# Performance work log

Measured on AMD Instinct MI355X. Metric: run time of the kernel, lower is better.

## Reference

```python
import math
import jax, jax.numpy as jnp
from jax import lax

D_MODEL = 2048
BATCH = 4
SEQ = 2048
DEPTH = 4

GDN_HEADS = 8
GDN_HEAD_DIM = 128
GDN_WIDTH = GDN_HEADS * GDN_HEAD_DIM
GDN_CONV = 4
GDN_CHUNK = 64
RWKV_HEAD_DIM = 64
RWKV_HEADS = 16
RWKV_WIDTH = RWKV_HEADS * RWKV_HEAD_DIM
RWKV_DECAY_LORA = 96
RWKV_ICLR_LORA = 96
RWKV_SHIFT_COLS = 3 * RWKV_WIDTH + RWKV_DECAY_LORA + RWKV_ICLR_LORA
RWKV_LN_EPS = 64e-5
S5_GROUP = 16
S5_WIDTH = 1024
S5_GROUPS = S5_WIDTH // S5_GROUP
S5_STATE = 64
N_BRANCH = 3
BRANCH_WIDTH = 1024
NORM_EPS = 1e-6

SPLIT_SIZES = (3 * GDN_WIDTH, GDN_WIDTH, GDN_HEADS, GDN_HEADS,
               RWKV_SHIFT_COLS, RWKV_WIDTH,
               S5_WIDTH, S5_WIDTH,
               N_BRANCH * D_MODEL)
IN_COLS = sum(SPLIT_SIZES)


def _split_cols(t, sizes):
    out, start = [], 0
    for s in sizes:
        out.append(t[..., start:start + s])
        start += s
    return out


def rms_norm(x, w, eps=NORM_EPS):
    xf = x.astype(jnp.float32)
    y = xf * lax.rsqrt(jnp.mean(xf * xf, axis=-1, keepdims=True) + eps)
    return (y * w.astype(jnp.float32)).astype(x.dtype)


def l2_normalize(x, eps=1e-6):
    return x * lax.rsqrt(jnp.sum(x * x, axis=-1, keepdims=True) + eps)


def causal_depthwise_conv(x, w):
    k_width, ch = w.shape
    return lax.conv_general_dilated(x, w[:, None, :].astype(x.dtype), window_strides=(1,),
                                    padding=[(k_width - 1, 0)],
                                    dimension_numbers=('NWC', 'WIO', 'NWC'),
                                    feature_group_count=ch)


def _to_chunks(t, n):
    bsz, _, h = t.shape[:3]
    t = t.reshape((bsz, n, GDN_CHUNK, h) + t.shape[3:])
    return t.transpose((1, 0, 3, 2) + tuple(range(4, t.ndim)))


def gated_delta_rule_chunked(q, k, v, beta, g):
    bsz, seq, h, dk = q.shape
    dv = v.shape[-1]
    n = seq // GDN_CHUNK
    q, k, v, beta, g = (_to_chunks(t, n) for t in (q, k, v, beta, g))
    g_cum = jnp.cumsum(g, axis=-1)
    idx = jnp.arange(GDN_CHUNK)
    strict = idx[:, None] > idx[None, :]
    incl = idx[:, None] >= idx[None, :]
    diff = g_cum[..., :, None] - g_cum[..., None, :]
    decay_strict = jnp.exp(jnp.where(strict, diff, -jnp.inf))
    decay_incl = jnp.exp(jnp.where(incl, diff, -jnp.inf))
    k_beta = k * beta[..., None]
    lower = jnp.einsum('nbhcd,nbhsd->nbhcs', k_beta, k) * decay_strict
    eye = jnp.eye(GDN_CHUNK, dtype=q.dtype)
    t_mat = lax.linalg.triangular_solve(eye + lower, jnp.broadcast_to(eye, lower.shape),
                                        left_side=True, lower=True)
    u = jnp.einsum('nbhcs,nbhse->nbhce', t_mat, v * beta[..., None])
    w = jnp.einsum('nbhcs,nbhsd->nbhcd', t_mat, k_beta * jnp.exp(g_cum)[..., None])
    attn = jnp.einsum('nbhcd,nbhsd->nbhcs', q, k) * decay_incl
    q_dec = q * jnp.exp(g_cum)[..., None]
    g_last = g_cum[..., -1]
    k_dec = k * jnp.exp(g_last[..., None] - g_cum)[..., None]

    def step(state, xs):
        q_i, k_i, u_i, w_i, a_i, gl_i = xs
        v_new = u_i - jnp.einsum('bhcd,bhde->bhce', w_i, state)
        o_i = (jnp.einsum('bhcd,bhde->bhce', q_i, state)
               + jnp.einsum('bhcs,bhse->bhce', a_i, v_new))
        state = state * jnp.exp(gl_i)[..., None, None] + jnp.einsum('bhcd,bhce->bhde', k_i, v_new)
        return state, o_i

    s0 = jnp.zeros((bsz, h, dk, dv), jnp.float32)
    _, o = lax.scan(step, s0, (q_dec, k_dec, u, w, attn, g_last))
    return o.transpose(1, 0, 3, 2, 4).reshape(bsz, seq, h, dv)


def gdn_branch(qkv, z, b_logit, a_logit, conv_w, a_log, dt_bias, norm_w):
    bsz, seq, _ = qkv.shape
    qkv = jax.nn.silu(causal_depthwise_conv(qkv, conv_w)).astype(jnp.float32)
    q, k, v = jnp.split(qkv, 3, axis=-1)
    hs = (bsz, seq, GDN_HEADS, GDN_HEAD_DIM)
    q = l2_normalize(q.reshape(hs)) * (GDN_HEAD_DIM ** -0.5)
    k = l2_normalize(k.reshape(hs))
    v = v.reshape(hs)
    beta = jax.nn.sigmoid(b_logit.astype(jnp.float32))
    g = -jnp.exp(a_log.astype(jnp.float32)) * jax.nn.softplus(
        a_logit.astype(jnp.float32) + dt_bias.astype(jnp.float32))
    o = gated_delta_rule_chunked(q, k, v, beta, g)
    o = rms_norm(o, norm_w) * jax.nn.silu(z.astype(jnp.float32).reshape(hs))
    return o.reshape(bsz, seq, GDN_WIDTH)


def rwkv7_scan(r, w, k, v, kk, a):
    bsz, seq, h, n = r.shape

    def step(state, xs):
        r_t, w_t, k_t, v_t, kk_t, a_t = xs
        sa = jnp.einsum('bhvk,bhk->bhv', state, -kk_t)
        state = (state * w_t[:, :, None, :] + sa[..., None] * (kk_t * a_t)[:, :, None, :]
                 + v_t[..., None] * k_t[:, :, None, :])
        return state, jnp.einsum('bhvk,bhk->bhv', state, r_t)

    xs = tuple(t.transpose(1, 0, 2, 3) for t in (r, w, k, v, kk, a))
    s0 = jnp.zeros((bsz, h, n, n), jnp.float32)
    _, y = lax.scan(step, s0, xs)
    return y.transpose(1, 0, 2, 3)


def rwkv7_branch(feat, z, mu, w0, w_up, a0, a_up, k_k, k_a, r_k, lnx_w, lnx_b):
    bsz, seq, _ = feat.shape
    f32 = jnp.float32
    feat = feat.astype(f32)
    prev = jnp.pad(feat[:, :-1], ((0, 0), (1, 0), (0, 0)))
    feat = feat + (prev - feat) * mu.astype(f32)
    r, k, v, wl, al = _split_cols(feat, (RWKV_WIDTH,) * 3 + (RWKV_DECAY_LORA, RWKV_ICLR_LORA))
    w_pre = w0.astype(f32) + jnp.tanh(wl) @ w_up.astype(f32)
    decay = jnp.exp(-jnp.exp(-jax.nn.softplus(-w_pre) - 0.5))
    a = jax.nn.sigmoid(a0.astype(f32) + al @ a_up.astype(f32))
    hs = (bsz, seq, RWKV_HEADS, RWKV_HEAD_DIM)
    kk = l2_normalize((k * k_k.astype(f32)).reshape(hs))
    k = k * (1.0 + (a - 1.0) * k_a.astype(f32))
    r, k, v, a, decay = (t.reshape(hs) for t in (r, k, v, a, decay))
    y = rwkv7_scan(r, decay, k, v, kk, a)
    mean = jnp.mean(y, axis=-1, keepdims=True)
    var = jnp.mean(jnp.square(y - mean), axis=-1, keepdims=True)
    y = ((y - mean) * lax.rsqrt(var + RWKV_LN_EPS) * lnx_w.astype(f32).reshape(RWKV_HEADS, RWKV_HEAD_DIM)
         + lnx_b.astype(f32).reshape(RWKV_HEADS, RWKV_HEAD_DIM))
    y = y + jnp.sum(r * k * r_k.astype(f32), axis=-1, keepdims=True) * v
    y = y * jax.nn.silu(z.astype(f32).reshape(hs))
    return y.reshape(bsz, seq, RWKV_WIDTH)


def s5_branch(u, z, a_re, a_im, log_dt, b_re, b_im, c_re, c_im, d_skip, glu_w, glu_b):
    bsz, seq, _ = u.shape
    f32 = jnp.float32
    u = u.astype(f32)
    ug = u.reshape(bsz, seq, S5_GROUPS, S5_GROUP)
    a_re, a_im, b_re, b_im, c_re, c_im = (t.astype(f32) for t in (a_re, a_im, b_re, b_im, c_re, c_im))
    dt = jnp.exp(log_dt.astype(f32))[:, None]
    mag = jnp.exp(a_re * dt)
    ab_re, ab_im = mag * jnp.cos(a_im * dt), mag * jnp.sin(a_im * dt)
    den = a_re * a_re + a_im * a_im
    coef_re = ((ab_re - 1.0) * a_re + ab_im * a_im) / den
    coef_im = (ab_im * a_re - (ab_re - 1.0) * a_im) / den
    bb_re = coef_re[..., None] * b_re - coef_im[..., None] * b_im
    bb_im = coef_re[..., None] * b_im + coef_im[..., None] * b_re
    bu_re = jnp.einsum('gpc,blgc->blgp', bb_re, ug)
    bu_im = jnp.einsum('gpc,blgc->blgp', bb_im, ug)
    shp = (1, seq, S5_GROUPS, S5_STATE)
    a_re_t = jnp.broadcast_to(ab_re, shp)
    a_im_t = jnp.broadcast_to(ab_im, shp)

    def combine(e1, e2):
        a1r, a1i, b1r, b1i = e1
        a2r, a2i, b2r, b2i = e2
        return (a1r * a2r - a1i * a2i, a1r * a2i + a1i * a2r,
                a2r * b1r - a2i * b1i + b2r, a2r * b1i + a2i * b1r + b2i)

    _, _, s_re, s_im = lax.associative_scan(combine, (a_re_t, a_im_t, bu_re, bu_im), axis=1)
    y = jnp.einsum('gcp,blgp->blgc', c_re, s_re) - jnp.einsum('gcp,blgp->blgc', c_im, s_im)
    y = y.reshape(bsz, seq, S5_WIDTH) + d_skip.astype(f32) * u
    y = jax.nn.gelu(y)
    y = y * jax.nn.sigmoid(y @ glu_w.astype(f32) + glu_b.astype(f32))
    return y * jax.nn.silu(z.astype(f32))


def setup_inputs(seed: int = 0) -> dict:
    key = jax.random.key(seed)
    ks = iter(jax.random.split(key, 40))
    f32 = jnp.float32

    def nrm(shape, s):
        return s * jax.random.normal(next(ks), shape, f32)

    def unif(shape, lo, hi):
        return jax.random.uniform(next(ks), shape, f32, lo, hi)

    gdn_dt = jnp.exp(unif((DEPTH, GDN_HEADS), math.log(1e-3), math.log(1e-1)))
    return {
        "x": nrm((BATCH, SEQ, D_MODEL), 1.0),
        "norm_w": 1.0 + nrm((DEPTH, D_MODEL), 0.02),
        "w_in": nrm((DEPTH, D_MODEL, IN_COLS), D_MODEL ** -0.5),
        "gdn_conv_w": nrm((DEPTH, GDN_CONV, 3 * GDN_WIDTH), GDN_CONV ** -0.5),
        "gdn_a_log": jnp.log(unif((DEPTH, GDN_HEADS), 1.0, 16.0)),
        "gdn_dt_bias": jnp.log(jnp.expm1(gdn_dt)),
        "gdn_norm_w": 1.0 + nrm((DEPTH, GDN_HEAD_DIM), 0.02),
        "rwkv_mu": unif((DEPTH, RWKV_SHIFT_COLS), 0.0, 1.0),
        "rwkv_w0": unif((DEPTH, RWKV_WIDTH), -6.5, -1.5),
        "rwkv_w_up": nrm((DEPTH, RWKV_DECAY_LORA, RWKV_WIDTH), 0.5 * RWKV_DECAY_LORA ** -0.5),
        "rwkv_a0": nrm((DEPTH, RWKV_WIDTH), 0.1),
        "rwkv_a_up": nrm((DEPTH, RWKV_ICLR_LORA, RWKV_WIDTH), 0.5 * RWKV_ICLR_LORA ** -0.5),
        "rwkv_k_k": 0.85 + nrm((DEPTH, RWKV_WIDTH), 0.05),
        "rwkv_k_a": 1.0 + nrm((DEPTH, RWKV_WIDTH), 0.05),
        "rwkv_r_k": nrm((DEPTH, RWKV_HEADS, RWKV_HEAD_DIM), 0.1),
        "rwkv_lnx_w": 1.0 + nrm((DEPTH, RWKV_WIDTH), 0.02),
        "rwkv_lnx_b": nrm((DEPTH, RWKV_WIDTH), 0.02),
        "s5_a_re": -0.5 + nrm((DEPTH, S5_GROUPS, S5_STATE), 0.01),
        "s5_a_im": jnp.pi * jnp.arange(S5_STATE, dtype=f32)[None, None, :] + nrm((DEPTH, S5_GROUPS, S5_STATE), 0.01),
        "s5_log_dt": unif((DEPTH, S5_GROUPS), math.log(1e-3), math.log(1e-1)),
        "s5_b_re": nrm((DEPTH, S5_GROUPS, S5_STATE, S5_GROUP), (2 * S5_GROUP) ** -0.5),
        "s5_b_im": nrm((DEPTH, S5_GROUPS, S5_STATE, S5_GROUP), (2 * S5_GROUP) ** -0.5),
        "s5_c_re": nrm((DEPTH, S5_GROUPS, S5_GROUP, S5_STATE), (2 * S5_STATE) ** -0.5),
        "s5_c_im": nrm((DEPTH, S5_GROUPS, S5_GROUP, S5_STATE), (2 * S5_STATE) ** -0.5),
        "s5_d": nrm((DEPTH, S5_WIDTH), 1.0),
        "s5_glu_w": nrm((DEPTH, S5_WIDTH, S5_WIDTH), S5_WIDTH ** -0.5),
        "s5_glu_b": nrm((DEPTH, S5_WIDTH), 0.02),
# ... rest of the reference not shown
```

## Files before the change

kernel.hip:

```cpp
#include <hip/hip_runtime.h>
#include <hip/hip_cooperative_groups.h>
#include <cstdio>
#include <cstdint>
namespace cg = cooperative_groups;
namespace pg8 {
#define PG8_LAS __attribute__((address_space(3)))
typedef unsigned short bf16_t;
typedef short bf16x8 __attribute__((ext_vector_type(8)));
typedef float f32x4 __attribute__((ext_vector_type(4)));
typedef unsigned u32x4 __attribute__((ext_vector_type(4)));
constexpr int BM = 256, BK = 64, HALF = 128, HTB = HALF * BK * 2  , STAGE_BYTES = 8 * HTB, NXCD = 8, WGM = 8;

__host__ __device__ __forceinline__ int lds_byte(int r, int c) { const int st = (r >> 4) * 2 + (c >> 5), rr = r & 15, cc = c & 31, ob = rr * 64 + cc * 2; return st * 1024 + (ob ^ (((ob >> 9) & 1) << 5)); }
__host__ __device__ __forceinline__ void stage_rc(int b, int& R, int& C) { const int st = b / 1024, sb = b % 1024, swz = sb ^ (((sb >> 9) & 1) << 5); R = (st >> 1) * 16 + swz / 64; C = (st & 1) * 32 + (swz % 64) / 2; }
__host__ __device__ __forceinline__ int perm32(int rho) { const int n = rho >> 4, i = rho & 15; return 8 * (i >> 2) + 4 * n + (i & 3); }

struct Unit { int pm, pn; };
struct Gemm { const bf16_t* A; const bf16_t* Bt; int M, N, K; };

struct StaticOrder {
    int nM, nN, nwg, G, c;
    __host__ __device__ void init(int M, int N, int G_, int c_) { nM = M / BM; nN = N / BM; nwg = nM * nN; G = G_; c = c_; }
    __host__ __device__ bool next(int i, Unit& u) const {
        const long L = (long)i * G + c; if (L >= nwg) return false;
// ... 120 lines not shown
            PG8_BAR; PG8_WAIT_L(0); PG8_MMA(0, 1, At, B1); PG8_BAR;
            PG8_LDA(At, 0, 1); PG8_STAGE(PG8_SA(0, 0), a2, voffA);
            PG8_BAR; PG8_WAIT_L(0); PG8_MMA(1, 0, At, B0); PG8_BAR; PG8_SCHED;
            PG8_STAGE(PG8_SB(0, 1), b2 + hstep, voffB);
            PG8_WAIT_V(6); PG8_BAR; PG8_MMA(1, 1, At, B1); PG8_BAR;
            PG8_LDB(B0, 1, 0); PG8_SCHED; PG8_LDA(At, 1, 0); PG8_STAGE(PG8_SA(0, 1), a2 + hstep, voffA);
            PG8_WAIT_L(8); PG8_BAR; PG8_WAIT_L(0); PG8_MMA(0, 0, At, B0); PG8_BAR; PG8_SCHED;
            PG8_LDB(B1, 1, 1); PG8_STAGE(PG8_SB(1, 0), b3, voffB);
            PG8_BAR; PG8_WAIT_L(0); PG8_MMA(0, 1, At, B1); PG8_BAR;
            PG8_LDA(At, 1, 1); PG8_STAGE(PG8_SA(1, 0), a3, voffA);
            PG8_BAR; PG8_WAIT_L(0); PG8_MMA(1, 0, At, B0); PG8_BAR; PG8_SCHED;
            PG8_STAGE(PG8_SB(1, 1), b3 + hstep, voffB);
            PG8_WAIT_V(6); PG8_BAR; PG8_MMA(1, 1, At, B1); PG8_BAR;
            }
        }
        if constexpr (ALIGN_EPI) { if (wr == 0) PG8_BAR; }
        if constexpr (!Epi::AFTER_DRAIN) { E(acc, cur, wr, wc, fr, fq); S.done(cur); }
        if (!has_next) break;
#pragma unroll
        for (int a = 0; a < 2; ++a)
#pragma unroll
            for (int b = 0; b < 2; ++b)
#pragma unroll
                for (int m = 0; m < 4; ++m)
#pragma unroll
                    for (int n = 0; n < 2; ++n) acc[a][b][m][n] = (f32x4){0.f, 0.f, 0.f, 0.f};
        cur = nxt; cA = nA; cB = nB; ++ui;
        if constexpr (ALIGN_EPI) { if (wr == 1) PG8_BAR; }
    }
    PG8_WAIT_V(0);
    if constexpr (!ALIGN_EPI) { if (wr == 0) PG8_BAR; }
    PG8_BAR;
    if constexpr (Epi::AFTER_DRAIN) { E.fused(acc, cur, wr, wc, fr, fq, lds, wid, lane); S.done(cur); }
#undef PG8_SA
#undef PG8_SB
#undef PG8_STAGE
#undef PG8_LDA
#undef PG8_LDB
#undef PG8_MMA
#undef PG8_WAIT_V
#undef PG8_WAIT_L
#undef PG8_BAR
#undef PG8_SCHED
}
}

#define GAS __attribute__((address_space(1)))
#define LAS __attribute__((address_space(3)))
typedef unsigned short bf16;
typedef unsigned u32x4 __attribute__((ext_vector_type(4)));
typedef unsigned u32x2 __attribute__((ext_vector_type(2)));
typedef float f32x4 __attribute__((ext_vector_type(4)));
typedef float f32x2 __attribute__((ext_vector_type(2)));

constexpr int NBATCH = 4, SEQ = 2048, TOK = NBATCH * SEQ, DM = 2048, DEPTH = 4;
constexpr int NIN = 16592, NINP = 16640;
constexpr int C_GQKV = 0, C_GZ = 3072, C_GB = 4096, C_GA = 4104, C_RF = 4112, C_RZ = 7376, C_SU = 8400, C_SZ = 9424, C_GATE = 10448;
constexpr int NWAVES = 8, NTHREADS = 512;
constexpr int LDS_BYTES = 147456;
constexpr int PH_PER_LAYER = 6, NPHASES = 2 + DEPTH * PH_PER_LAYER;

constexpr size_t MiB = 1u << 20;
constexpr size_t WS_WIN = 0, WS_WGLU = 260 * MiB, WS_WBR = 268 * MiB, WS_WOUT = 316 * MiB, WS_XN = 348 * MiB, WS_PROJ = 380 * MiB;
constexpr size_t WS_GQ = 640 * MiB, WS_GK = 672 * MiB, WS_GV = 704 * MiB, WS_GEG = 736 * MiB, WS_GBE = 737 * MiB, WS_GO = 738 * MiB;
constexpr size_t WS_RR = 770 * MiB, WS_RW = 802 * MiB, WS_RK = 834 * MiB, WS_RV = 866 * MiB, WS_RKK = 898 * MiB, WS_RKA = 930 * MiB, WS_RBON = 962 * MiB, WS_RY = 963 * MiB;
constexpr size_t WS_SY = 995 * MiB, WS_OBR = 1011 * MiB, WS_ACCF = 1059 * MiB, WS_MRG = 1123 * MiB, WS_CTL = 1155 * MiB, WS_END = 1156 * MiB;
constexpr size_t CTL_SS = 65536, CTL_ZERO_BYTES = CTL_SS + (size_t)DEPTH * TOK * 8;
constexpr int MISC_OFF = 147392;
static_assert((size_t)DEPTH * NINP * DM * 2 == 260 * MiB && (size_t)TOK * NINP * 2 == 260 * MiB, "ws map");

__device__ __forceinline__ unsigned f2bf(float f) { unsigned u = __builtin_bit_cast(unsigned, f); return (u + 0x7fffu + ((u >> 16) & 1u)) >> 16; }
__device__ __forceinline__ unsigned pk2(float lo, float hi) { return f2bf(lo) | (f2bf(hi) << 16); }
__device__ __forceinline__ float bflo(unsigned w) { return __builtin_bit_cast(float, w << 16); }
__device__ __forceinline__ float bfhi(unsigned w) { return __builtin_bit_cast(float, w & 0xffff0000u); }
__device__ __forceinline__ float bf1(bf16 h) { return __builtin_bit_cast(float, (unsigned)h << 16); }
__device__ __forceinline__ float sigmoidf_(float x) { return 1.f / (1.f + __expf(-x)); }
__device__ __forceinline__ float siluf_(float x) { return x / (1.f + __expf(-x)); }
__device__ __forceinline__ float softplusf_(float x) { return x > 20.f ? x : log1pf(expf(x)); }
__device__ __forceinline__ float gelu_tanh(float y) { const float t = 0.7978845608028654f * (y + 0.044715f * y * y * y); const float th = 1.f - 2.f / (1.f + __expf(2.f * t)); return 0.5f * y * (1.f + th); }
template <int CTRL> __device__ __forceinline__ float dppf(float v) { return __builtin_bit_cast(float, __builtin_amdgcn_update_dpp(0, __builtin_bit_cast(int, v), CTRL, 0xF, 0xF, true)); }
__device__ __forceinline__ float allred8(float v) { v += dppf<0xB1>(v); v += dppf<0x4E>(v); v += dppf<0x141>(v); return v; }
__device__ __forceinline__ float allred16(float v) { v = allred8(v); v += dppf<0x140>(v); return v; }
__device__ __forceinline__ float wave_sum(float v) {
#pragma unroll
    for (int o = 1; o < 64; o <<= 1) v += __shfl_xor(v, o);
    return v;
}
__device__ __forceinline__ void unpack8(const u32x4 w, float (&f)[8]) { f[0] = bflo(w.x); f[1] = bfhi(w.x); f[2] = bflo(w.y); f[3] = bfhi(w.y); f[4] = bflo(w.z); f[5] = bfhi(w.z); f[6] = bflo(w.w); f[7] = bfhi(w.w); }
__device__ __forceinline__ u32x4 pack8(const float (&f)[8]) { u32x4 w; w.x = pk2(f[0], f[1]); w.y = pk2(f[2], f[3]); w.z = pk2(f[4], f[5]); w.w = pk2(f[6], f[7]); return w; }

namespace pg8 {
struct EpiGlu {
    static constexpr bool PERM = true, AFTER_DRAIN = false;
    const bf16* Y1; const bf16* PROJ; const float* bias; bf16* O;
    __device__ __forceinline__ void operator()(const f32x4 (&acc)[2][2][4][2], const Unit& u, int wr, int wc, int fr, int fq) const {
        int row0 = u.pm * BM + wr * 64 + fr, col0 = u.pn * BM + wc * 32 + 8 * fq;
        asm volatile("" : "+v"(row0), "+v"(col0));
#pragma unroll
        for (int bj = 0; bj < 2; ++bj) {
            const int col = col0 + bj * HALF;
            const f32x4 b0 = *(const f32x4*)(bias + col), b1 = *(const f32x4*)(bias + col + 4);
#pragma unroll
            for (int ai = 0; ai < 2; ++ai)
#pragma unroll
                for (int m = 0; m < 4; ++m) {
                    const size_t row = (size_t)(row0 + ai * HALF + m * 16);
                    const u32x4 y8 = *(const u32x4*)(Y1 + row * 1024 + col), z8 = *(const u32x4*)(PROJ + row * NINP + C_SZ + col);
                    float y[8], z[8], o[8]; unpack8(y8, y); unpack8(z8, z);
                    const f32x4 v0 = acc[ai][bj][m][0] + b0, v1 = acc[ai][bj][m][1] + b1;
                    const float a[8] = {v0[0], v0[1], v0[2], v0[3], v1[0], v1[1], v1[2], v1[3]};
#pragma unroll
                    for (int e = 0; e < 8; ++e) o[e] = y[e] * sigmoidf_(a[e]) * siluf_(z[e]);
                    *(u32x4*)(O + row * 1024 + col) = pack8(o);
                    asm volatile("" ::: "memory");
                }
        }
    }
};
struct EpiBranch {
// ... 143 lines not shown
            XB_SPIN(xb_ld(&bar[XB_XGEN(b.x)]) == gen, bar);
            __builtin_amdgcn_fence(__ATOMIC_ACQUIRE, "agent");
            asm volatile("s_waitcnt vmcnt(0)" ::: "memory");
        }
    }
    __syncthreads();
}

struct Args { const float* in[31]; float* out; unsigned char* ws; int ph_lo, ph_hi; };
struct Ctx { int tid, lane, wave, vcu, G, gw, NGW; LAS unsigned char* lds; unsigned char* ws; };

__device__ __forceinline__ void transpose_item(const float* W, int K, int N, bf16* WT, LAS float* scr, int kb, int nb, int lane) {
    const int k0 = 64 * kb, n0 = 64 * nb, nq = 4 * (lane & 15), kr = lane >> 4; const bool nv = n0 + nq < N;
    f32x4 v[16];
#pragma unroll
    for (int i = 0; i < 16; ++i) v[i] = nv ? *(const f32x4*)(W + (size_t)(k0 + 4 * i + kr) * N + n0 + nq) : (f32x4){0.f, 0.f, 0.f, 0.f};
#pragma unroll
    for (int i = 0; i < 16; ++i) { LAS float* d = scr + (4 * i + kr) * 65 + nq; d[0] = v[i].x; d[1] = v[i].y; d[2] = v[i].z; d[3] = v[i].w; }
    asm volatile("s_waitcnt lgkmcnt(0)" ::: "memory");
    const int c = lane & 7;
#pragma unroll
    for (int j = 0; j < 8; ++j) { const int nn = (lane >> 3) + 8 * j; const LAS float* s = scr + (8 * c) * 65 + nn;
        u32x4 o; o.x = pk2(s[0 * 65], s[1 * 65]); o.y = pk2(s[2 * 65], s[3 * 65]); o.z = pk2(s[4 * 65], s[5 * 65]); o.w = pk2(s[6 * 65], s[7 * 65]);
        *(u32x4*)(WT + (size_t)(n0 + nn) * K + k0 + 8 * c) = o; }
    asm volatile("s_waitcnt lgkmcnt(0)" ::: "memory");
}

__device__ __forceinline__ void rms_row(const float* xrow, const float* w, bf16* obf, unsigned long long* ss, float* of32, int lane) {
    f32x4 v[8]; float s = 0.f;
#pragma unroll
    for (int j = 0; j < 8; ++j) { v[j] = *(const f32x4*)(xrow + 4 * lane + 256 * j); s += (v[j].x * v[j].x + v[j].y * v[j].y) + (v[j].z * v[j].z + v[j].w * v[j].w); }
    s = wave_sum(s);
    const float r = obf ? 1.f : 1.f / sqrtf(s * (1.f / DM) + 1e-6f);
#pragma unroll
    for (int j = 0; j < 8; ++j) { const f32x4 ww = *(const f32x4*)(w + 4 * lane + 256 * j); const f32x4 o = v[j] * r * ww;
        if (obf) { u32x2 p; p.x = pk2(o.x, o.y); p.y = pk2(o.z, o.w); *(u32x2*)(obf + 4 * lane + 256 * j) = p; }
        else *(f32x4*)(of32 + 4 * lane + 256 * j) = o; }
    if (obf && lane == 0) *ss = (unsigned long long)(s * 65536.f + 0.5f);
}

__device__ __forceinline__ void phase0(const Ctx& F, const Args& a) {
    LAS float* scr = (LAS float*)(F.lds + F.wave * 16640);
    constexpr int I_IN = 32 * 260, I_GLU = 16 * 16, I_BR = 16 * 32, I_OUT = 32 * 32, IL = I_IN + I_GLU + 3 * I_BR + I_OUT;
    bf16* WIN = (bf16*)(F.ws + WS_WIN); bf16* WGLU = (bf16*)(F.ws + WS_WGLU); bf16* WBR = (bf16*)(F.ws + WS_WBR); bf16* WOUT = (bf16*)(F.ws + WS_WOUT);
    for (int it = F.gw; it < DEPTH * IL; it += F.NGW) {
        const int l = it / IL; int r = it - l * IL;
        if (r < I_IN) { transpose_item(a.in[2] + (size_t)l * DM * NIN, DM, NIN, WIN + (size_t)l * NINP * DM, scr, r / 260, r % 260, F.lane); continue; } r -= I_IN;
        if (r < I_GLU) { transpose_item(a.in[25] + (size_t)l * 1024 * 1024, 1024, 1024, WGLU + (size_t)l * 1024 * 1024, scr, r / 16, r % 16, F.lane); continue; } r -= I_GLU;
        if (r < 3 * I_BR) { const int br = r / I_BR, r2 = r - br * I_BR;
            transpose_item(a.in[28] + (size_t)(l * 3 + br) * 1024 * DM, 1024, DM, WBR + (size_t)(l * 3 + br) * DM * 1024, scr, r2 / 32, r2 % 32, F.lane); continue; } r -= 3 * I_BR;
        transpose_item(a.in[29] + (size_t)l * DM * DM, DM, DM, WOUT + (size_t)l * DM * DM, scr, r / 32, r % 32, F.lane);
    }
    bf16* XN = (bf16*)(F.ws + WS_XN);
    unsigned long long* SS0 = (unsigned long long*)(F.ws + WS_CTL + CTL_SS);
    for (int m = F.gw; m < TOK; m += F.NGW) rms_row(a.in[0] + (size_t)m * DM, a.in[1], XN + (size_t)m * DM, SS0 + m, nullptr, F.lane);
}

__device__ __forceinline__ void prep_gdn(const Ctx& F, const Args& a, int l) {
    const bf16* PROJ = (const bf16*)(F.ws + WS_PROJ);
    float* GQ = (float*)(F.ws + WS_GQ); float* GK = (float*)(F.ws + WS_GK); float* GV = (float*)(F.ws + WS_GV); float* GEG = (float*)(F.ws + WS_GEG); float* GBE = (float*)(F.ws + WS_GBE);
    const float* cw = a.in[3] + (size_t)l * 4 * 3072;
    for (int it = F.gw; it < 2048; it += F.NGW) {
        const int h = it & 7, ch = (it >> 3) & 63, b = it >> 9;
        const int t0 = ch * 32; const int c = 2 * F.lane;
        float w[3][4][2], hist[3][3][2];
#pragma unroll
        for (int p = 0; p < 3; ++p)
#pragma unroll
            for (int j = 0; j < 4; ++j) { const f32x2 ww = *(const f32x2*)(cw + j * 3072 + p * 1024 + h * 128 + c); w[p][j][0] = ww.x; w[p][j][1] = ww.y; }
#pragma unroll
        for (int p = 0; p < 3; ++p)
#pragma unroll
            for (int j = 0; j < 3; ++j) { const int t = t0 - 3 + j; unsigned x = 0u;
                if (t >= 0) x = *(const unsigned*)(PROJ + (size_t)(b * SEQ + t) * NINP + C_GQKV + p * 1024 + h * 128 + c);
                hist[p][j][0] = bflo(x); hist[p][j][1] = bfhi(x); }
        const float alog = a.in[4][l * 8 + h], dtb = a.in[5][l * 8 + h]; const float aexp = expf(alog);
        for (int tt = 0; tt < 32; ++tt) {
            const size_t tok = (size_t)(b * SEQ + t0 + tt);
            float o[3][2];
#pragma unroll
            for (int p = 0; p < 3; ++p) {
                const unsigned x = *(const unsigned*)(PROJ + tok * NINP + C_GQKV + p * 1024 + h * 128 + c);
                const float x0 = bflo(x), x1 = bfhi(x);
                const float y0 = w[p][0][0] * hist[p][0][0] + w[p][1][0] * hist[p][1][0] + w[p][2][0] * hist[p][2][0] + w[p][3][0] * x0;
                const float y1 = w[p][0][1] * hist[p][0][1] + w[p][1][1] * hist[p][1][1] + w[p][2][1] * hist[p][2][1] + w[p][3][1] * x1;
                hist[p][0][0] = hist[p][1][0]; hist[p][1][0] = hist[p][2][0]; hist[p][2][0] = x0;
                hist[p][0][1] = hist[p][1][1]; hist[p][1][1] = hist[p][2][1]; hist[p][2][1] = x1;
                o[p][0] = siluf_(y0); o[p][1] = siluf_(y1);
            }
            const float sq = wave_sum(o[0][0] * o[0][0] + o[0][1] * o[0][1]), sk = wave_sum(o[1][0] * o[1][0] + o[1][1] * o[1][1]);
            const float rq = 0.08838834764831845f / sqrtf(sq + 1e-6f), rk = 1.f / sqrtf(sk + 1e-6f);
            const size_t off = tok * 1024 + h * 128 + c;
            *(unsigned*)((bf16*)GQ + off) = pk2(o[0][0] * rq, o[0][1] * rq);
            *(unsigned*)((bf16*)GK + off) = pk2(o[1][0] * rk, o[1][1] * rk);
            *(unsigned*)((bf16*)GV + off) = pk2(o[2][0], o[2][1]);
            if (F.lane == 0) {
                const float bl = bf1(PROJ[tok * NINP + C_GB + h]), al = bf1(PROJ[tok * NINP + C_GA + h]);
                GBE[tok * 8 + h] = sigmoidf_(bl);
                GEG[tok * 8 + h] = expf(-aexp * softplusf_(al + dtb));
            }
        }
    }
}

__device__ __forceinline__ float mix2(unsigned c, unsigned p, float mu0, float mu1, float& o1) {
    const float c0 = bflo(c), c1 = bfhi(c), p0 = bflo(p), p1 = bfhi(p);
    o1 = c1 + (p1 - c1) * mu1; return c0 + (p0 - c0) * mu0;
}
__device__ __forceinline__ void prep_rwkv(const Ctx& F, const Args& a, int l) {
    const bf16* PROJ = (const bf16*)(F.ws + WS_PROJ);
    float* RR = (float*)(F.ws + WS_RR); float* RW = (float*)(F.ws + WS_RW); float* RK = (float*)(F.ws + WS_RK); float* RV = (float*)(F.ws + WS_RV);
    float* RKK = (float*)(F.ws + WS_RKK); float* RKA = (float*)(F.ws + WS_RKA); float* RBON = (float*)(F.ws + WS_RBON);
    const float* mu = a.in[7] + (size_t)l * 3264; const float* w0 = a.in[8] + l * 1024; const float* wup = a.in[9] + (size_t)l * 96 * 1024;
    const float* a0 = a.in[10] + l * 1024; const float* aup = a.in[11] + (size_t)l * 96 * 1024; const float* kk_ = a.in[12] + l * 1024; const float* ka_ = a.in[13] + l * 1024; const float* rk_ = a.in[14] + l * 1024;
    LAS float* A1 = (LAS float*)F.lds; LAS float* A2 = A1 + 16 * 96;
    const int j = F.tid, c = 2 * j;
    const f32x2 mur = *(const f32x2*)(mu + c), muk = *(const f32x2*)(mu + 1024 + c), muv = *(const f32x2*)(mu + 2048 + c);
    const f32x2 w0v = *(const f32x2*)(w0 + c), a0v = *(const f32x2*)(a0 + c), kkv = *(const f32x2*)(kk_ + c), kav = *(const f32x2*)(ka_ + c), rkv = *(const f32x2*)(rk_ + c);
    for (int tile = F.vcu; tile < TOK / 16; tile += F.G) {
        __syncthreads();
        for (int e = F.tid; e < 16 * 192; e += NTHREADS) {
            const int tl = e / 192, i = e - tl * 192; const size_t tok = (size_t)tile * 16 + tl;
            const float cur = bf1(PROJ[tok * NINP + C_RF + 3072 + i]);
            const float prv = (tok & (SEQ - 1)) ? bf1(PROJ[(tok - 1) * NINP + C_RF + 3072 + i]) : 0.f;
            const float m = cur + (prv - cur) * mu[3072 + i];
            if (i < 96) A1[tl * 96 + i] = tanhf(m); else A2[tl * 96 + i - 96] = m;
        }
        __syncthreads();
        float accw[16][2], acca[16][2];
#pragma unroll
        for (int tl = 0; tl < 16; ++tl) { accw[tl][0] = 0.f; accw[tl][1] = 0.f; acca[tl][0] = 0.f; acca[tl][1] = 0.f; }
        for (int i = 0; i < 96; i += 4) {
            f32x2 wu[4], au[4];
#pragma unroll
            for (int q = 0; q < 4; ++q) { wu[q] = *(const f32x2*)(wup + (size_t)(i + q) * 1024 + c); au[q] = *(const f32x2*)(aup + (size_t)(i + q) * 1024 + c); }
#pragma unroll
            for (int tl = 0; tl < 16; ++tl) {
                const f32x4 x1 = *(const LAS f32x4*)(A1 + tl * 96 + i), x2 = *(const LAS f32x4*)(A2 + tl * 96 + i);
#pragma unroll
                for (int q = 0; q < 4; ++q) { accw[tl][0] += x1[q] * wu[q].x; accw[tl][1] += x1[q] * wu[q].y; acca[tl][0] += x2[q] * au[q].x; acca[tl][1] += x2[q] * au[q].y; }
            }
        }
#pragma unroll
        for (int tl = 0; tl < 16; ++tl) {
            const size_t tok = (size_t)tile * 16 + tl; const bool hp = (tok & (SEQ - 1)) != 0;
            const bf16* cp = PROJ + tok * NINP + C_RF + c; const bf16* pp = cp - NINP;
            const unsigned cr = *(const unsigned*)cp, ck = *(const unsigned*)(cp + 1024), cv = *(const unsigned*)(cp + 2048);
            const unsigned pr = hp ? *(const unsigned*)pp : 0u, pk = hp ? *(const unsigned*)(pp + 1024) : 0u, pv = hp ? *(const unsigned*)(pp + 2048) : 0u;
            float r1, k1, v1; const float r0 = mix2(cr, pr, mur.x, mur.y, r1), k0 = mix2(ck, pk, muk.x, muk.y, k1), v0 = mix2(cv, pv, muv.x, muv.y, v1);
            const float wp0 = w0v.x + accw[tl][0], wp1 = w0v.y + accw[tl][1];
            const float d0 = expf(-expf(-softplusf_(-wp0) - 0.5f)), d1 = expf(-expf(-softplusf_(-wp1) - 0.5f));
            const float aa0 = sigmoidf_(a0v.x + acca[tl][0]), aa1 = sigmoidf_(a0v.y + acca[tl][1]);
            const float q0 = k0 * kkv.x, q1 = k1 * kkv.y;
            float ss = q0 * q0 + q1 * q1;
#pragma unroll
            for (int o = 1; o < 32; o <<= 1) ss += __shfl_xor(ss, o);
            const float rn = 1.f / sqrtf(ss + 1e-6f); const float n0 = q0 * rn, n1 = q1 * rn;
            const float km0 = k0 * (1.f + (aa0 - 1.f) * kav.x), km1 = k1 * (1.f + (aa1 - 1.f) * kav.y);
            float bo = r0 * km0 * rkv.x + r1 * km1 * rkv.y;
#pragma unroll
            for (int o = 1; o < 32; o <<= 1) bo += __shfl_xor(bo, o);
            const size_t off = tok * 1024 + c;
            *(unsigned*)((bf16*)RR + off) = pk2(r0, r1); *(f32x2*)(RW + off) = (f32x2){d0, d1}; *(unsigned*)((bf16*)RK + off) = pk2(km0, km1); *(unsigned*)((bf16*)RV + off) = pk2(v0, v1);
            *(f32x2*)(RKK + off) = (f32x2){-n0, -n1}; *(unsigned*)((bf16*)RKA + off) = pk2(n0 * aa0, n1 * aa1);
            if ((F.lane & 31) == 0) RBON[tok * 16 + (c >> 6)] = bo;
        }
    }
}

#ifndef SCM
#define SCM 7
#endif
#ifndef REPM
#define REPM 0
#endif
constexpr int CH = 32;
#define WFENCE() do { __builtin_amdgcn_fence(__ATOMIC_RELEASE, "wavefront"); __builtin_amdgcn_wave_barrier(); __builtin_amdgcn_fence(__ATOMIC_ACQUIRE, "wavefront"); } while (0)

struct GStep { f32x4 k0, k1, q0, q1; float v, eg, be; };
constexpr int G_BUF = 2 * CH * 128 + CH * 32 + 2 * CH;
__device__ __forceinline__ void gdn_lds(GStep& s, const LAS float* buf, int st, int rg, int colL) {
    s.k0 = *(const LAS f32x4*)(buf + st * 128 + rg * 4); s.k1 = *(const LAS f32x4*)(buf + st * 128 + 64 + rg * 4);
    s.q0 = *(const LAS f32x4*)(buf + CH * 128 + st * 128 + rg * 4); s.q1 = *(const LAS f32x4*)(buf + CH * 128 + st * 128 + 64 + rg * 4);
    s.v = buf[2 * CH * 128 + st * 32 + colL]; s.eg = buf[2 * CH * 128 + CH * 32 + st]; s.be = buf[2 * CH * 128 + CH * 32 + CH + st];
}
__device__ __forceinline__ void gdn_step(const GStep& s, f32x2 (&S)[4], LAS float* ob, bool wr) {
    const f32x2 k01 = s.k0.xy, k23 = s.k0.zw, k45 = s.k1.xy, k67 = s.k1.zw;
    const f32x2 a2 = (k01 * S[0] + k23 * S[1]) + (k45 * S[2] + k67 * S[3]);
    const float ks = allred16(a2.x + a2.y);
    const float cc = s.be * (s.v - s.eg * ks);
    S[0] = S[0] * s.eg + k01 * cc; S[1] = S[1] * s.eg + k23 * cc; S[2] = S[2] * s.eg + k45 * cc; S[3] = S[3] * s.eg + k67 * cc;
    const f32x2 o2 = (s.q0.xy * S[0] + s.q0.zw * S[1]) + (s.q1.xy * S[2] + s.q1.zw * S[3]);
    const float o = allred16(o2.x + o2.y);
    if (wr) *ob = o;
}
struct GStage { u32x4 k, q, v; float e; };
__device__ __forceinline__ void gdn_gload(GStage& g, const bf16* GK, const bf16* GQ, const bf16* GV, const float* GEG, const float* GBE, int t0, int tid) {
    { const int st = tid >> 4, f8 = tid & 15; g.k = *(const u32x4*)(GK + (size_t)(t0 + st) * 1024 + 8 * f8); g.q = *(const u32x4*)(GQ + (size_t)(t0 + st) * 1024 + 8 * f8); }
    { const int i = tid & 127; g.v = *(const u32x4*)(GV + (size_t)(t0 + (i >> 2)) * 1024 + 8 * (i & 3)); }
    { const int i = tid & 63; const float* p = (i < 32 ? GEG : GBE); g.e = p[(size_t)(t0 + (i & 31)) * 8]; }
}
__device__ __forceinline__ void st8(LAS float* d, const u32x4 w) { float f[8]; unpack8(w, f); *(LAS f32x4*)d = (f32x4){f[0], f[1], f[2], f[3]}; *(LAS f32x4*)(d + 4) = (f32x4){f[4], f[5], f[6], f[7]}; }
__device__ __forceinline__ void gdn_gstore(const GStage& g, LAS float* buf, int tid) {
    st8(buf + 8 * tid, g.k); st8(buf + CH * 128 + 8 * tid, g.q);
    if (tid < 128) st8(buf + 2 * CH * 128 + 8 * tid, g.v);
// ... 36 lines not shown
    s.w = *(const LAS f32x4*)(buf + st * 64 + 4 * cq); s.n = *(const LAS f32x4*)(buf + CH * 64 + st * 64 + 4 * cq); s.a = *(const LAS f32x4*)(buf + 2 * CH * 64 + st * 64 + 4 * cq);
    s.k = *(const LAS f32x4*)(buf + 3 * CH * 64 + st * 64 + 4 * cq); s.r = *(const LAS f32x4*)(buf + 4 * CH * 64 + st * 64 + 4 * cq); s.v = buf[5 * CH * 64 + st * 32 + rowL];
}
__device__ __forceinline__ void rwkv_step(const RStep& s, f32x4& S, LAS float* ob, bool wr) {
    float sa = (S.x * s.n.x + S.y * s.n.y) + (S.z * s.n.z + S.w * s.n.w);
    sa = allred16(sa);
    S = S * s.w + sa * s.a + s.v * s.k;
    float y = (S.x * s.r.x + S.y * s.r.y) + (S.z * s.r.z + S.w * s.r.w);
    y = allred16(y);
    if (wr) *ob = y;
}
struct RStage { f32x4 x[2]; u32x4 y[3], v; };
__device__ __forceinline__ void rwkv_gload(RStage& g, const float* RW, const float* RN, const bf16* RA, const bf16* RKp, const bf16* RRp, const bf16* RV, int t0, int tid) {
    { const int st = tid >> 4, f4 = tid & 15; g.x[0] = *(const f32x4*)(RW + (size_t)(t0 + st) * 1024 + 4 * f4); g.x[1] = *(const f32x4*)(RN + (size_t)(t0 + st) * 1024 + 4 * f4); }
    { const int i = tid & 255; const size_t o = (size_t)(t0 + (i >> 3)) * 1024 + 8 * (i & 7); g.y[0] = *(const u32x4*)(RA + o); g.y[1] = *(const u32x4*)(RKp + o); g.y[2] = *(const u32x4*)(RRp + o); }
    { const int i = tid & 127; g.v = *(const u32x4*)(RV + (size_t)(t0 + (i >> 2)) * 1024 + 8 * (i & 3)); }
}
__device__ __forceinline__ void rwkv_gstore(const RStage& g, LAS float* buf, int tid) {
    *(LAS f32x4*)(buf + 4 * tid) = g.x[0]; *(LAS f32x4*)(buf + CH * 64 + 4 * tid) = g.x[1];
    if (tid < 256) { st8(buf + 2 * CH * 64 + 8 * tid, g.y[0]); st8(buf + 3 * CH * 64 + 8 * tid, g.y[1]); st8(buf + 4 * CH * 64 + 8 * tid, g.y[2]); }
    else if (tid < 384) st8(buf + 5 * CH * 64 + 8 * (tid - 256), g.v);
}
__device__ __forceinline__ void rwkv_block(const Ctx& F, int vb) {
    const int bh = vb >> 1, hf = vb & 1, b = bh >> 4, h = bh & 15, rowL = F.wave * 4 + (F.lane >> 4), cq = F.lane & 15;
    const size_t base = (size_t)b * SEQ * 1024 + h * 64;
    const float* RW = (const float*)(F.ws + WS_RW) + base; const float* RN = (const float*)(F.ws + WS_RKK) + base;
    const bf16* RA = (const bf16*)(F.ws + WS_RKA) + base; const bf16* RKp = (const bf16*)(F.ws + WS_RK) + base; const bf16* RRp = (const bf16*)(F.ws + WS_RR) + base;
    const bf16* RV = (const bf16*)(F.ws + WS_RV) + base + hf * 32;
    float* RY = (float*)(F.ws + WS_RY) + base + hf * 32;
    LAS float* lb = (LAS float*)F.lds; LAS float* obase = lb + 2 * R_BUF;
    f32x4 S = {0.f, 0.f, 0.f, 0.f};
    const bool wr = cq == 0;
    RStage g;
    rwkv_gload(g, RW, RN, RA, RKp, RRp, RV, 0, F.tid); rwkv_gstore(g, lb, F.tid);
    __syncthreads();
    for (int c = 0; c < SEQ / CH; ++c) {
        const LAS float* buf = lb + (c & 1) * R_BUF; LAS float* ob = obase + (c & 1) * (CH * 32) + rowL;
        if (c + 1 < SEQ / CH) rwkv_gload(g, RW, RN, RA, RKp, RRp, RV, (c + 1) * CH, F.tid);
        RStep R0, R1, R2, R3;
        rwkv_lds(R0, buf, 0, cq, rowL); rwkv_lds(R1, buf, 1, cq, rowL);
#pragma unroll 1
        for (int s = 0; s < CH; s += 4) {
            rwkv_lds(R2, buf, s + 2, cq, rowL); rwkv_step(R0, S, ob + s * 32, wr);
            rwkv_lds(R3, buf, s + 3, cq, rowL); rwkv_step(R1, S, ob + (s + 1) * 32, wr);
            rwkv_lds(R0, buf, (s + 4) & (CH - 1), cq, rowL); rwkv_step(R2, S, ob + (s + 2) * 32, wr);
            rwkv_lds(R1, buf, (s + 5) & (CH - 1), cq, rowL); rwkv_step(R3, S, ob + (s + 3) * 32, wr);
        }
        if (c + 1 < SEQ / CH) rwkv_gstore(g, lb + ((c + 1) & 1) * R_BUF, F.tid);
        __syncthreads();
        if (F.tid < 256) *(f32x4*)(RY + (size_t)(c * CH + (F.tid >> 3)) * 1024 + 4 * (F.tid & 7)) = *(const LAS f32x4*)(obase + (c & 1) * (CH * 32) + 4 * F.tid);
    }
}

typedef short bf16x8_t __attribute__((ext_vector_type(8)));
constexpr int S5_SROW = 136;
constexpr int S5_WAVE_B = 16 * S5_SROW * 2 + 1024;
__device__ __forceinline__ void s5_block(const Ctx& F, const Args& a, int l, int it) {
    const int b = it >> 6, g = it & 63, p = F.lane, tl = F.lane >> 4, c = F.lane & 15, w = F.wave;
    const bf16* PROJ = (const bf16*)(F.ws + WS_PROJ); bf16* SY = (bf16*)(F.ws + WS_SY);
    LAS float* se = (LAS float*)F.lds;
    LAS unsigned char* wb = F.lds + 4096 + w * S5_WAVE_B;
    LAS bf16* sbuf = (LAS bf16*)wb; LAS float* uall = (LAS float*)(wb + 16 * S5_SROW * 2);
    const size_t gp = ((size_t)l * 64 + g) * 64 + p;
    const float dt = expf(a.in[19][l * 64 + g]); const float are = a.in[17][gp], aim = a.in[18][gp];
    const float mag = expf(are * dt), abr = mag * cosf(aim * dt), abi = mag * sinf(aim * dt);
    const float den = are * are + aim * aim, cr = ((abr - 1.f) * are + abi * aim) / den, ci = (abi * are - (abr - 1.f) * aim) / den;
    float Bre[16], Bim[16];
#pragma unroll
    for (int q = 0; q < 4; ++q) { const f32x4 br = *(const f32x4*)(a.in[20] + gp * 16 + 4 * q), bi = *(const f32x4*)(a.in[21] + gp * 16 + 4 * q);
#pragma unroll
        for (int e = 0; e < 4; ++e) { Bre[4 * q + e] = cr * br[e] - ci * bi[e]; Bim[4 * q + e] = cr * bi[e] + ci * br[e]; } }
    bf16x8_t Cf[4];
    { const size_t cb = (((size_t)l * 64 + g) * 16 + c) * 64;
#pragma unroll
      for (int m = 0; m < 4; ++m) { const int k0 = 32 * m + 8 * tl; const float* src = (k0 < 64 ? a.in[22] + cb + k0 : a.in[23] + cb + (k0 - 64)); const float sg = k0 < 64 ? 1.f : -1.f;
          const f32x4 x0 = *(const f32x4*)src, x1 = *(const f32x4*)(src + 4);
          u32x4 pk; pk.x = pk2(sg * x0.x, sg * x0.y); pk.y = pk2(sg * x0.z, sg * x0.w); pk.z = pk2(sg * x1.x, sg * x1.y); pk.w = pk2(sg * x1.z, sg * x1.w);
          Cf[m] = __builtin_bit_cast(bf16x8_t, pk); } }
    const float dsk = a.in[24][l * 1024 + g * 16 + c];
    const int tw = 256 * w;
    const bf16* up = PROJ + ((size_t)b * SEQ + tw) * NINP + C_SU + g * 16;
    float sr = 0.f, si = 0.f;
    {
        bf16 ucur = up[(size_t)tl * NINP + c], unxt = up[(size_t)(4 + tl) * NINP + c];
        for (int t = 0; t < 256; t += 4) {
            uall[F.lane] = bf1(ucur);
            WFENCE();
            const int tn = (t + 8 < 256) ? t + 8 : t;
            const bf16 unn = up[(size_t)(tn + tl) * NINP + c];
#pragma unroll
            for (int j = 0; j < 4; ++j) {
                float br = 0.f, bi = 0.f;
#pragma unroll
                for (int q = 0; q < 4; ++q) { const f32x4 u4 = *(const LAS f32x4*)(uall + j * 16 + 4 * q);
#pragma unroll
                    for (int e = 0; e < 4; ++e) { br += Bre[4 * q + e] * u4[e]; bi += Bim[4 * q + e] * u4[e]; } }
                const float nr = abr * sr - abi * si + br, ni = abr * si + abi * sr + bi; sr = nr; si = ni;
            }
            WFENCE();
            ucur = unxt; unxt = unn;
        }
    }
    se[w * 128 + p] = sr; se[w * 128 + 64 + p] = si;
    __syncthreads();
    {
        float pr = abr, pi = abi;
#pragma unroll
// ... 189 lines not shown
```

Before: 6.710 ms.

## Run RWKV LoRA up-projections on MFMA with pre-transposed bf16 weights

The RWKV prep stage's decay and in-context-learning-rate LoRA up-projections (16 tokens x 96 x 1024) move from per-thread fp32 FMA loops with register accumulators to bf16 MFMA 16x16x32 tiles. The up-projection weights are transposed into a bf16 workspace once in phase 0, the LoRA activations are staged in LDS as bf16, and the results go to LDS for the elementwise stage. This is meant to cut FMA work and register pressure, at the cost of bf16 rounding of LoRA inputs and weights, an extra barrier, and more LDS use.

```diff
diff --git a/kernel.hip b/kernel.hip
--- a/kernel.hip
+++ b/kernel.hip
@@ -196,6 +196,7 @@
 typedef unsigned u32x2 __attribute__((ext_vector_type(2)));
 typedef float f32x4 __attribute__((ext_vector_type(4)));
 typedef float f32x2 __attribute__((ext_vector_type(2)));
+typedef short bf16x8_t __attribute__((ext_vector_type(8)));
 
 constexpr int NBATCH = 4, SEQ = 2048, TOK = NBATCH * SEQ, DM = 2048, DEPTH = 4;
 constexpr int NIN = 16592, NINP = 16640;
@@ -208,7 +209,7 @@
 constexpr size_t WS_WIN = 0, WS_WGLU = 260 * MiB, WS_WBR = 268 * MiB, WS_WOUT = 316 * MiB, WS_XN = 348 * MiB, WS_PROJ = 380 * MiB;
 constexpr size_t WS_GQ = 640 * MiB, WS_GK = 672 * MiB, WS_GV = 704 * MiB, WS_GEG = 736 * MiB, WS_GBE = 737 * MiB, WS_GO = 738 * MiB;
 constexpr size_t WS_RR = 770 * MiB, WS_RW = 802 * MiB, WS_RK = 834 * MiB, WS_RV = 866 * MiB, WS_RKK = 898 * MiB, WS_RKA = 930 * MiB, WS_RBON = 962 * MiB, WS_RY = 963 * MiB;
-constexpr size_t WS_SY = 995 * MiB, WS_OBR = 1011 * MiB, WS_ACCF = 1059 * MiB, WS_MRG = 1123 * MiB, WS_CTL = 1155 * MiB, WS_END = 1156 * MiB;
+constexpr size_t WS_SY = 995 * MiB, WS_OBR = 1011 * MiB, WS_ACCF = 1059 * MiB, WS_MRG = 1123 * MiB, WS_CTL = 1155 * MiB, WS_LORA = 1156 * MiB, WS_END = 1158 * MiB;
 constexpr size_t CTL_SS = 65536, CTL_ZERO_BYTES = CTL_SS + (size_t)DEPTH * TOK * 8;
 constexpr int MISC_OFF = 147392;
 static_assert((size_t)DEPTH * NINP * DM * 2 == 260 * MiB && (size_t)TOK * NINP * 2 == 260 * MiB, "ws map");
@@ -458,6 +459,15 @@
         transpose_item(a.in[29] + (size_t)l * DM * DM, DM, DM, WOUT + (size_t)l * DM * DM, scr, r / 32, r % 32, F.lane);
     }
     bf16* XN = (bf16*)(F.ws + WS_XN);
+    {
+        bf16* LT = (bf16*)(F.ws + WS_LORA);
+        for (int it = F.gw * 64 + F.lane; it < DEPTH * 2 * 1024 * 12; it += F.NGW * 64) {
+            const int kg = it % 12, n = (it / 12) & 1023, lw = it / (12 * 1024), l = lw >> 1, which = lw & 1;
+            const float* src = (which ? a.in[11] : a.in[9]) + (size_t)l * 96 * 1024 + (size_t)(8 * kg) * 1024 + n;
+            u32x4 o; o.x = pk2(src[0], src[1024]); o.y = pk2(src[2048], src[3072]); o.z = pk2(src[4096], src[5120]); o.w = pk2(src[6144], src[7168]);
+            *(u32x4*)(LT + ((size_t)lw * 1024 + n) * 96 + 8 * kg) = o;
+        }
+    }
     unsigned long long* SS0 = (unsigned long long*)(F.ws + WS_CTL + CTL_SS);
     for (int m = F.gw; m < TOK; m += F.NGW) rms_row(a.in[0] + (size_t)m * DM, a.in[1], XN + (size_t)m * DM, SS0 + m, nullptr, F.lane);
 }
@@ -519,7 +529,10 @@
     float* RKK = (float*)(F.ws + WS_RKK); float* RKA = (float*)(F.ws + WS_RKA); float* RBON = (float*)(F.ws + WS_RBON);
     const float* mu = a.in[7] + (size_t)l * 3264; const float* w0 = a.in[8] + l * 1024; const float* wup = a.in[9] + (size_t)l * 96 * 1024;
     const float* a0 = a.in[10] + l * 1024; const float* aup = a.in[11] + (size_t)l * 96 * 1024; const float* kk_ = a.in[12] + l * 1024; const float* ka_ = a.in[13] + l * 1024; const float* rk_ = a.in[14] + l * 1024;
-    LAS float* A1 = (LAS float*)F.lds; LAS float* A2 = A1 + 16 * 96;
+    constexpr int AROW = 104;
+    LAS bf16* A1 = (LAS bf16*)F.lds; LAS bf16* A2 = A1 + 16 * AROW;
+    LAS float* LW = (LAS float*)(F.lds + 8192); LAS float* LA = LW + 16 * 1024;
+    const bf16* LTw = (const bf16*)(F.ws + WS_LORA) + (size_t)(2 * l) * 1024 * 96; const bf16* LTa = LTw + 1024 * 96;
     const int j = F.tid, c = 2 * j;
     const f32x2 mur = *(const f32x2*)(mu + c), muk = *(const f32x2*)(mu + 1024 + c), muv = *(const f32x2*)(mu + 2048 + c);
     const f32x2 w0v = *(const f32x2*)(w0 + c), a0v = *(const f32x2*)(a0 + c), kkv = *(const f32x2*)(kk_ + c), kav = *(const f32x2*)(ka_ + c), rkv = *(const f32x2*)(rk_ + c);
@@ -530,23 +543,28 @@
             const float cur = bf1(PROJ[tok * NINP + C_RF + 3072 + i]);
             const float prv = (tok & (SEQ - 1)) ? bf1(PROJ[(tok - 1) * NINP + C_RF + 3072 + i]) : 0.f;
             const float m = cur + (prv - cur) * mu[3072 + i];
-            if (i < 96) A1[tl * 96 + i] = tanhf(m); else A2[tl * 96 + i - 96] = m;
+            if (i < 96) A1[tl * AROW + i] = (bf16)f2bf(tanhf(m)); else A2[tl * AROW + i - 96] = (bf16)f2bf(m);
         }
         __syncthreads();
-        float accw[16][2], acca[16][2];
-#pragma unroll
-        for (int tl = 0; tl < 16; ++tl) { accw[tl][0] = 0.f; accw[tl][1] = 0.f; acca[tl][0] = 0.f; acca[tl][1] = 0.f; }
-        for (int i = 0; i < 96; i += 4) {
-            f32x2 wu[4], au[4];
-#pragma unroll
-            for (int q = 0; q < 4; ++q) { wu[q] = *(const f32x2*)(wup + (size_t)(i + q) * 1024 + c); au[q] = *(const f32x2*)(aup + (size_t)(i + q) * 1024 + c); }
-#pragma unroll
-            for (int tl = 0; tl < 16; ++tl) {
-                const f32x4 x1 = *(const LAS f32x4*)(A1 + tl * 96 + i), x2 = *(const LAS f32x4*)(A2 + tl * 96 + i);
-#pragma unroll
-                for (int q = 0; q < 4; ++q) { accw[tl][0] += x1[q] * wu[q].x; accw[tl][1] += x1[q] * wu[q].y; acca[tl][0] += x2[q] * au[q].x; acca[tl][1] += x2[q] * au[q].y; }
+        {
+            const int row = F.lane & 15, quad = F.lane >> 4;
+            bf16x8_t fw[3], fa[3];
+#pragma unroll
+            for (int ks = 0; ks < 3; ++ks) { fw[ks] = *(const LAS bf16x8_t*)(A1 + row * AROW + 32 * ks + 8 * quad); fa[ks] = *(const LAS bf16x8_t*)(A2 + row * AROW + 32 * ks + 8 * quad); }
+#pragma unroll 2
+            for (int nt = 0; nt < 8; ++nt) {
+                const int n = 128 * F.wave + 16 * nt + row;
+                f32x4 aw = {0.f, 0.f, 0.f, 0.f}, aa = {0.f, 0.f, 0.f, 0.f};
+#pragma unroll
+                for (int ks = 0; ks < 3; ++ks) {
+                    const bf16x8_t bw = *(const bf16x8_t*)(LTw + (size_t)n * 96 + 32 * ks + 8 * quad), ba = *(const bf16x8_t*)(LTa + (size_t)n * 96 + 32 * ks + 8 * quad);
+                    aw = __builtin_amdgcn_mfma_f32_16x16x32_bf16(fw[ks], bw, aw, 0, 0, 0); aa = __builtin_amdgcn_mfma_f32_16x16x32_bf16(fa[ks], ba, aa, 0, 0, 0);
+                }
+#pragma unroll
+                for (int r = 0; r < 4; ++r) { LW[(4 * quad + r) * 1024 + n] = aw[r]; LA[(4 * quad + r) * 1024 + n] = aa[r]; }
             }
         }
+        __syncthreads();
 #pragma unroll
         for (int tl = 0; tl < 16; ++tl) {
             const size_t tok = (size_t)tile * 16 + tl; const bool hp = (tok & (SEQ - 1)) != 0;
@@ -554,9 +572,10 @@
             const unsigned cr = *(const unsigned*)cp, ck = *(const unsigned*)(cp + 1024), cv = *(const unsigned*)(cp + 2048);
             const unsigned pr = hp ? *(const unsigned*)pp : 0u, pk = hp ? *(const unsigned*)(pp + 1024) : 0u, pv = hp ? *(const unsigned*)(pp + 2048) : 0u;
             float r1, k1, v1; const float r0 = mix2(cr, pr, mur.x, mur.y, r1), k0 = mix2(ck, pk, muk.x, muk.y, k1), v0 = mix2(cv, pv, muv.x, muv.y, v1);
-            const float wp0 = w0v.x + accw[tl][0], wp1 = w0v.y + accw[tl][1];
+            const f32x2 lw = *(const LAS f32x2*)(LW + tl * 1024 + c), la = *(const LAS f32x2*)(LA + tl * 1024 + c);
+            const float wp0 = w0v.x + lw.x, wp1 = w0v.y + lw.y;
             const float d0 = expf(-expf(-softplusf_(-wp0) - 0.5f)), d1 = expf(-expf(-softplusf_(-wp1) - 0.5f));
-            const float aa0 = sigmoidf_(a0v.x + acca[tl][0]), aa1 = sigmoidf_(a0v.y + acca[tl][1]);
+            const float aa0 = sigmoidf_(a0v.x + la.x), aa1 = sigmoidf_(a0v.y + la.y);
             const float q0 = k0 * kkv.x, q1 = k1 * kkv.y;
             float ss = q0 * q0 + q1 * q1;
 #pragma unroll
@@ -699,7 +718,6 @@
     }
 }
 
-typedef short bf16x8_t __attribute__((ext_vector_type(8)));
 constexpr int S5_SROW = 136;
 constexpr int S5_WAVE_B = 16 * S5_SROW * 2 + 1024;
 __device__ __forceinline__ void s5_block(const Ctx& F, const Args& a, int l, int it) {
```

Result: faster. 6.485 ms (-3.4%).
